# Performance work log

Measured on AMD Instinct MI355X. Metric: run time of the kernel, lower is better.

## Reference

```python
"""Two-layer hybrid bidirectional encoder trunk.

Layer l (macaron, Conformer style):
  x = x + 1/2 * SwiGLU_1(RMSNorm(x))
  x = x + Mixer_l(RMSNorm(x))
  x = x + 1/2 * SwiGLU_2(RMSNorm(x))
Even layers: Mixer = [chunked gMLP spatial gating (A) | differential attention (B)]
  as parallel head groups behind one combined input projection and one output projection.
Odd layers:  Mixer = [multi-head latent attention (C) | GQA with 2-D axial rotary (D)]
  as parallel head groups behind one combined input projection and one output projection.
Input  x: (BATCH, SEQ, D_MODEL) float32.  Output: (BATCH, SEQ, D_MODEL).
"""
import jax, jax.numpy as jnp
from jax import lax
import numpy as np

D_MODEL = 1024
BATCH = 2
SEQ = 8192
DEPTH = 2

BLOCK_Q = 128
ROPE_THETA = 10000.0
GRID_W = 64
EPS = 1e-6
D_FF = 2816
N_EVEN = (DEPTH + 1) // 2
N_ODD = DEPTH // 2
GMLP_GROUPS = 8
GMLP_GROUP_DIM = 64
GMLP_CHUNK = 128
GMLP_WIDTH = GMLP_GROUPS * GMLP_GROUP_DIM
DIFF_HEADS = 4
DIFF_D = 64
DIFF_V = 2 * DIFF_D
MLA_HEADS = 8
MLA_Q_RANK = 256
MLA_KV_RANK = 128
MLA_NOPE = 64
MLA_ROPE = 32
MLA_V = 64
GQA_Q_HEADS = 8
GQA_KV_HEADS = 2
GQA_GROUP = GQA_Q_HEADS // GQA_KV_HEADS
GQA_DIM = 64

EVEN_IN = 2 * GMLP_WIDTH + 2 * DIFF_HEADS * 2 * DIFF_D + DIFF_HEADS * DIFF_V
EVEN_OUT = GMLP_WIDTH + DIFF_HEADS * DIFF_V
ODD_IN = (MLA_Q_RANK + MLA_KV_RANK + MLA_ROPE
          + GQA_Q_HEADS * GQA_DIM + 2 * GQA_KV_HEADS * GQA_DIM)
ODD_OUT = MLA_HEADS * MLA_V + GQA_Q_HEADS * GQA_DIM


def rmsnorm(x, g):
    xf = x.astype(jnp.float32)
    y = xf * lax.rsqrt(jnp.mean(xf * xf, axis=-1, keepdims=True) + EPS)
    return (y * g.astype(jnp.float32)).astype(x.dtype)


def rope_angles(pos, dim):
    inv = ROPE_THETA ** (-jnp.arange(0, dim, 2, dtype=jnp.float32) / dim)
    ang = pos.astype(jnp.float32)[:, None] * inv[None, :]
    return jnp.cos(ang), jnp.sin(ang)


def apply_rope(x, cos, sin):
    shape = (cos.shape[0],) + (1,) * (x.ndim - 3) + (cos.shape[-1],)
    c = cos.reshape(shape)
    s = sin.reshape(shape)
    xf = x.astype(jnp.float32)
    x1, x2 = jnp.split(xf, 2, axis=-1)
    return jnp.concatenate([x1 * c - x2 * s, x1 * s + x2 * c], axis=-1).astype(x.dtype)


def axial_rope(x, row_cs, col_cs):
    half = x.shape[-1] // 2
    return jnp.concatenate([apply_rope(x[..., :half], *row_cs),
                            apply_rope(x[..., half:], *col_cs)], axis=-1)


def to_blocks(t):
    b, s = t.shape[:2]
    t = t.reshape((b, s // BLOCK_Q, BLOCK_Q) + t.shape[2:])
    return jnp.moveaxis(t, 1, 0)


def from_blocks(t):
    t = jnp.moveaxis(t, 0, 1)
    return t.reshape((t.shape[0], t.shape[1] * t.shape[2]) + t.shape[3:])


def gqa_attention(q, k, v):
    scale = q.shape[-1] ** -0.5

    def blk(qb):
        s = jnp.einsum('bqhgd,bshd->bhgqs', qb, k).astype(jnp.float32) * scale
        p = jax.nn.softmax(s, axis=-1).astype(v.dtype)
        return jnp.einsum('bhgqs,bshe->bqhge', p, v)

    return from_blocks(lax.map(blk, to_blocks(q)))


def swiglu(h, w_gu, w_down):
    g, u = jnp.split(h @ w_gu, 2, axis=-1)
    return (jax.nn.silu(g) * u) @ w_down


def mixer_gmlp(u, v, sgu_norm, w_s, b_s):
    b, s, _ = v.shape
    vc = v.reshape(b, s // GMLP_CHUNK, GMLP_CHUNK, GMLP_GROUPS, GMLP_GROUP_DIM)
    vc = rmsnorm(vc, sgu_norm)
    mixed = jnp.einsum('gij,bcjgd->bcigd', w_s, vc) + b_s.T[:, :, None]
    return u * mixed.reshape(b, s, GMLP_WIDTH)


def mixer_diff(q, k, v, q_norm, k_norm, lam_q1, lam_k1, lam_q2, lam_k2,
               sub_norm, lam_init, cos, sin):
    b, s = q.shape[:2]
    q = apply_rope(rmsnorm(q, q_norm), cos, sin)
    k = apply_rope(rmsnorm(k, k_norm), cos, sin)
    f32 = jnp.float32
    lam = (jnp.exp(jnp.sum(lam_q1.astype(f32) * lam_k1.astype(f32)))
           - jnp.exp(jnp.sum(lam_q2.astype(f32) * lam_k2.astype(f32))) + lam_init)
    scale = DIFF_D ** -0.5

    def blk(qb):
        sc = jnp.einsum('bqhmd,bshmd->bhmqs', qb, k).astype(f32) * scale
        p = jax.nn.softmax(sc, axis=-1)
        w = (p[:, :, 0] - lam * p[:, :, 1]).astype(v.dtype)
        return jnp.einsum('bhqs,bshe->bqhe', w, v)

    o = from_blocks(lax.map(blk, to_blocks(q)))
    o = rmsnorm(o, sub_norm) * (1.0 - lam_init)
    return o.reshape(b, s, DIFF_HEADS * DIFF_V)


def setup_inputs(seed: int = 0) -> dict:
    key = jax.random.key(seed)
    ks = iter(jax.random.split(key, 40))
    f32 = jnp.float32

    def w(shape, fan_in):
        return jax.random.normal(next(ks), shape, f32) * (fan_in ** -0.5)

    def gain(shape):
        return 1.0 + 0.02 * jax.random.normal(next(ks), shape, f32)

    def small(shape, scale):
        return scale * jax.random.normal(next(ks), shape, f32)

    d = D_MODEL
    return {
        "x": jax.random.normal(next(ks), (BATCH, SEQ, d), f32),
        "ffn1_norm": gain((DEPTH, d)),
        "ffn1_w_gu": w((DEPTH, d, 2 * D_FF), d),
        "ffn1_w_down": w((DEPTH, D_FF, d), D_FF),
        "ffn2_norm": gain((DEPTH, d)),
        "ffn2_w_gu": w((DEPTH, d, 2 * D_FF), d),
        "ffn2_w_down": w((DEPTH, D_FF, d), D_FF),
        "ev_norm": gain((N_EVEN, d)),
        "ev_w_in": w((N_EVEN, d, EVEN_IN), d),
        "ev_sgu_norm": gain((N_EVEN, GMLP_GROUPS, GMLP_GROUP_DIM)),
        "ev_w_s": w((N_EVEN, GMLP_GROUPS, GMLP_CHUNK, GMLP_CHUNK), GMLP_CHUNK),
        "ev_b_s": gain((N_EVEN, GMLP_GROUPS, GMLP_CHUNK)),
        "ev_q_norm": gain((N_EVEN, DIFF_D)),
        "ev_k_norm": gain((N_EVEN, DIFF_D)),
        "ev_lam_q1": small((N_EVEN, DIFF_D), 0.1),
        "ev_lam_k1": small((N_EVEN, DIFF_D), 0.1),
        "ev_lam_q2": small((N_EVEN, DIFF_D), 0.1),
        "ev_lam_k2": small((N_EVEN, DIFF_D), 0.1),
        "ev_sub_norm": gain((N_EVEN, DIFF_V)),
        "ev_w_out": w((N_EVEN, EVEN_OUT, d), EVEN_OUT),
        "od_norm": gain((N_ODD, d)),
        "od_w_in": w((N_ODD, d, ODD_IN), d),
        "od_cq_norm": gain((N_ODD, MLA_Q_RANK)),
        "od_ckv_norm": gain((N_ODD, MLA_KV_RANK)),
        "od_w_uq": w((N_ODD, MLA_Q_RANK, MLA_HEADS * (MLA_NOPE + MLA_ROPE)), MLA_Q_RANK),
        "od_w_ukv": w((N_ODD, MLA_KV_RANK, MLA_HEADS * (MLA_NOPE + MLA_V)), MLA_KV_RANK),
        "od_mla_q_norm": gain((N_ODD, MLA_NOPE + MLA_ROPE)),
        "od_mla_k_norm": gain((N_ODD, MLA_NOPE + MLA_ROPE)),
        "od_gqa_q_norm": gain((N_ODD, GQA_DIM)),
        "od_gqa_k_norm": gain((N_ODD, GQA_DIM)),
        "od_w_out": w((N_ODD, ODD_OUT, d), ODD_OUT),
    }


def reference(x, ffn1_norm, ffn1_w_gu, ffn1_w_down, ffn2_norm, ffn2_w_gu, ffn2_w_down,
              ev_norm, ev_w_in, ev_sgu_norm, ev_w_s, ev_b_s, ev_q_norm, ev_k_norm,
              ev_lam_q1, ev_lam_k1, ev_lam_q2, ev_lam_k2, ev_sub_norm, ev_w_out,
              od_norm, od_w_in, od_cq_norm, od_ckv_norm, od_w_uq, od_w_ukv,
              od_mla_q_norm, od_mla_k_norm, od_gqa_q_norm, od_gqa_k_norm, od_w_out):
    b, s, _ = x.shape
    rows = s // GRID_W
    pos = jnp.arange(s, dtype=jnp.int32)
    row_idx = jnp.repeat(jnp.arange(rows, dtype=jnp.int32), GRID_W)
    col_idx = jnp.tile(jnp.arange(GRID_W, dtype=jnp.int32), rows)
    cs_full = rope_angles(pos, DIFF_D)
    cs_mla = rope_angles(pos, MLA_ROPE)
    cs_row = rope_angles(row_idx, GQA_DIM // 2)
    cs_col = rope_angles(col_idx, GQA_DIM // 2)

    for l in range(DEPTH):
        x = x + 0.5 * swiglu(rmsnorm(x, ffn1_norm[l]), ffn1_w_gu[l], ffn1_w_down[l])
        if l % 2 == 0:
            i = l // 2
            proj = rmsnorm(x, ev_norm[i]) @ ev_w_in[i]
            a_uv, bq, bk, bv = jnp.split(
                proj, [2 * GMLP_WIDTH, 2 * GMLP_WIDTH + 2 * DIFF_HEADS * DIFF_D,
                       2 * GMLP_WIDTH + 4 * DIFF_HEADS * DIFF_D], axis=-1)
            u, v = jnp.split(jax.nn.gelu(a_uv), 2, axis=-1)
            out_a = mixer_gmlp(u, v, ev_sgu_norm[i], ev_w_s[i], ev_b_s[i])
            lam_init = 0.8 - 0.6 * float(np.exp(-0.3 * l))
            out_b = mixer_diff(
                bq.reshape(b, s, DIFF_HEADS, 2, DIFF_D),
                bk.reshape(b, s, DIFF_HEADS, 2, DIFF_D),
                bv.reshape(b, s, DIFF_HEADS, DIFF_V),
                ev_q_norm[i], ev_k_norm[i], ev_lam_q1[i], ev_lam_k1[i],
                ev_lam_q2[i], ev_lam_k2[i], ev_sub_norm[i], lam_init, *cs_full)
            mix = jnp.concatenate([out_a, out_b], axis=-1) @ ev_w_out[i]
        else:
            i = l // 2
            proj = rmsnorm(x, od_norm[i]) @ od_w_in[i]
            o1 = MLA_Q_RANK
            o2 = o1 + MLA_KV_RANK
            o3 = o2 + MLA_ROPE
            o4 = o3 + GQA_Q_HEADS * GQA_DIM
            o5 = o4 + GQA_KV_HEADS * GQA_DIM
            c_q, c_kv, k_pe, gq, gk, gv = jnp.split(proj, [o1, o2, o3, o4, o5], axis=-1)
            q = (rmsnorm(c_q, od_cq_norm[i]) @ od_w_uq[i]).reshape(
                b, s, MLA_HEADS, MLA_NOPE + MLA_ROPE)
            kv = (rmsnorm(c_kv, od_ckv_norm[i]) @ od_w_ukv[i]).reshape(
                b, s, MLA_HEADS, MLA_NOPE + MLA_V)
            k_nope, v_c = jnp.split(kv, [MLA_NOPE], axis=-1)
            k = jnp.concatenate(
                [k_nope, jnp.broadcast_to(k_pe[:, :, None, :], (b, s, MLA_HEADS, MLA_ROPE))],
                axis=-1)
            q = rmsnorm(q, od_mla_q_norm[i])
            k = rmsnorm(k, od_mla_k_norm[i])
            q = jnp.concatenate([q[..., :MLA_NOPE], apply_rope(q[..., MLA_NOPE:], *cs_mla)], axis=-1)
            k = jnp.concatenate([k[..., :MLA_NOPE], apply_rope(k[..., MLA_NOPE:], *cs_mla)], axis=-1)
            out_c = gqa_attention(q[:, :, :, None, :], k, v_c).reshape(b, s, MLA_HEADS * MLA_V)
            qd = rmsnorm(gq.reshape(b, s, GQA_KV_HEADS, GQA_GROUP, GQA_DIM), od_gqa_q_norm[i])
            kd = rmsnorm(gk.reshape(b, s, GQA_KV_HEADS, GQA_DIM), od_gqa_k_norm[i])
            vd = gv.reshape(b, s, GQA_KV_HEADS, GQA_DIM)
            qd = axial_rope(qd, cs_row, cs_col)
            kd = axial_rope(kd, cs_row, cs_col)
            out_d = gqa_attention(qd, kd, vd).reshape(b, s, GQA_Q_HEADS * GQA_DIM)
            mix = jnp.concatenate([out_c, out_d], axis=-1) @ od_w_out[i]
        x = x + mix
        x = x + 0.5 * swiglu(rmsnorm(x, ffn2_norm[l]), ffn2_w_gu[l], ffn2_w_down[l])
    return x
```

## Files before the change

### kernel.hip

```cpp
#include <hip/hip_runtime.h>
#include <hip/hip_cooperative_groups.h>
#include <stdint.h>
#include <stdio.h>
#include <type_traits>
namespace cg = cooperative_groups;

typedef unsigned short bf16_t;
typedef __attribute__((ext_vector_type(8))) short bf16x8;
typedef __attribute__((ext_vector_type(16))) float f32x16;
typedef __attribute__((ext_vector_type(4))) float f32x4;
typedef __attribute__((ext_vector_type(4))) unsigned u32x4;
typedef __attribute__((ext_vector_type(2))) unsigned u32x2;
typedef float f32x2_t __attribute__((ext_vector_type(2)));
typedef __bf16 bf16x2_t __attribute__((ext_vector_type(2)));

constexpr int T = 16384, S = 8192, DM = 1024, DFF = 2816;
constexpr float EPS = 1e-6f;
constexpr float LOG2E = 1.4426950408889634f;

constexpr size_t O_CTL = 0;
constexpr size_t O_COS64 = 16384;
constexpr size_t O_SIN64 = O_COS64 + (size_t)8192 * 32 * 4;
constexpr size_t O_COS32 = O_SIN64 + (size_t)8192 * 32 * 4;
constexpr size_t O_SIN32 = O_COS32 + (size_t)8192 * 16 * 4;
// ... 866 lines not shown
#pragma unroll
            for (int e = 0; e < 8; ++e) ss += v[bj][e] * v[bj][e];
          ss = grp_sum(ss);
          if (fq == 0) ssq2[(unsigned)tok * 8 + gi] = ss;
          bf16_t* dst = (gi < 4) ? cq + (unsigned)tok * 256 + gi * 64 + 8 * fq : ckv + (unsigned)tok * 128 + (gi - 4) * 64 + 8 * fq;
          st8_bf16(dst, v[0]); st8_bf16(dst + 32, v[1]);
        } else if (gi == 6) {
          float* dst = kpe + (unsigned)tok * 32 + 8 * fq;
          *(f32x4*)dst = (f32x4){v[0][0], v[0][1], v[0][2], v[0][3]}; *(f32x4*)(dst + 4) = (f32x4){v[0][4], v[0][5], v[0][6], v[0][7]};
        } else if (gi < 17) {
          const bool isq = gi < 15; const float* gn = isq ? gq_norm : gk_norm;
          float ss = 0.f;
#pragma unroll
          for (int bj = 0; bj < 2; ++bj)
#pragma unroll
            for (int e = 0; e < 8; ++e) ss += v[bj][e] * v[bj][e];
          const float rn = rsqrtf(grp_sum(ss) * (1.f / 64.f) + EPS) * (isq ? 0.125f * LOG2E : 1.f);
          float kk = 0.f;
#pragma unroll
          for (int bj = 0; bj < 2; ++bj) {
            const unsigned ao = (unsigned)(bj == 0 ? (pos >> 6) : (pos & 63)) * 16 + 8 * (fq & 1);
            const f32x4 c0 = *(const f32x4*)(cos32 + ao), c1 = *(const f32x4*)(cos32 + ao + 4), s0 = *(const f32x4*)(sin32 + ao), s1 = *(const f32x4*)(sin32 + ao + 4);
#pragma unroll
            for (int e = 0; e < 8; ++e) {
              const float own = v[bj][e] * rn * gn[32 * bj + 8 * fq + e];
              const float oth = lane32_partner(own, lane);
              const float cc = e < 4 ? c0[e & 3] : c1[e & 3], sn = e < 4 ? s0[e & 3] : s1[e & 3];
              v[bj][e] = (fq < 2) ? own * cc - oth * sn : oth * sn + own * cc;
              kk += v[bj][e] * v[bj][e];
            }
          }
          bf16_t* dst = isq ? qd + ((unsigned)(bb * 8 + (gi - 7)) * S + pos) * 64 + 8 * fq : kd + ((unsigned)(bb * 2 + (gi - 15)) * S + pos) * 64 + 8 * fq;
          st8_bf16(dst, v[0]); st8_bf16(dst + 32, v[1]);
          if (!isq) kmx_run = fmaxf(kmx_run, grp_sum(kk));
        } else {
          bf16_t* dst = vtd + ((unsigned)(bb * 2 + (gi - 17)) * 64 + 8 * fq) * S + pos;
#pragma unroll
          for (int bj = 0; bj < 2; ++bj)
#pragma unroll
            for (int e = 0; e < 8; ++e) dst[(unsigned)(32 * bj + e) * S] = f2bf(v[bj][e]);
        }
        if (m & 1) asm volatile("" ::: "memory");
      }
    }
    if (gi == 15 || gi == 16) wave_atomic_max_pos(kmx_run, kmax2 + 32 + ((u.pm * 256) >> 13) * 2 + (gi - 15));
  }
};

template <int DQK, int DV>
__device__ __forceinline__ void attn_pass(const bf16_t* __restrict__ qh, const bf16_t* __restrict__ kh, const bf16_t* __restrict__ vth, int q0, char* smem, f32x16 (&o)[DV / 32], float kmax) {
  constexpr int KP = (DQK + 8) * 2, VP = 144, KSB = 64 * KP, VSB = DV * VP;
  constexpr int CK = DQK / 8, TKC = 64 * CK, NKC = (TKC + 511) / 512, NVC = DV / 64, NKS = DQK / 16, NEB = DV / 32, NT = S / 64;
  char* sK = smem; char* sV = smem + 2 * KSB;
  int tid = threadIdx.x; asm volatile("" : "+v"(tid));
  const int lane = tid & 63, wid = tid >> 6, r = lane & 31, h = lane >> 5;
  bf16x8 qf[NKS];
  {
    const bf16_t* qrow = qh + (size_t)(q0 + 32 * wid + r) * DQK + 8 * h;
#pragma unroll
    for (int ks = 0; ks < NKS; ++ks) qf[ks] = *(const bf16x8*)(qrow + 16 * ks);
  }
  int klo[NKC], vlo[NVC];
  const bf16_t* vg0 = vth + (size_t)(tid >> 3) * S + (tid & 7) * 8;
  const bool k1 = (TKC % 512 == 0) || (tid < TKC % 512);
#pragma unroll
  for (int j = 0; j < NKC; ++j) { const int c = tid + 512 * j; klo[j] = (c / CK) * KP + (c % CK) * 16; }
#pragma unroll
  for (int j = 0; j < NVC; ++j) { const int c = tid + 512 * j; vlo[j] = (c >> 3) * VP + (c & 7) * 16; }
  u32x4 rk[NKC], rv[NVC], rk1[NKC];
  const int rot = (int)((blockIdx.x >> 3) * 4u) & (NT - 1);
#define LOADK(dst, t) do { _Pragma("unroll") for (int j = 0; j < NKC; ++j) if (j == 0 || k1) dst[j] = *(const u32x4*)(kh + (size_t)(((t) + rot) & (NT - 1)) * 64 * DQK + (size_t)(tid + 512 * j) * 8); } while (0)
#define LOADV(dst, t) do { _Pragma("unroll") for (int j = 0; j < NVC; ++j) dst[j] = *(const u32x4*)(vg0 + (size_t)(64 * j) * S + (size_t)(((t) + rot) & (NT - 1)) * 64); } while (0)
#define STOREK(src, slot) do { _Pragma("unroll") for (int j = 0; j < NKC; ++j) if (j == 0 || k1) *(u32x4*)(sK + (slot) * KSB + klo[j]) = src[j]; } while (0)
#define STOREV(src, slot) do { _Pragma("unroll") for (int j = 0; j < NVC; ++j) *(u32x4*)(sV + (slot) * VSB + vlo[j]) = src[j]; } while (0)
  LOADK(rk, 0); LOADV(rv, 0); LOADK(rk1, 1);
#pragma unroll
  for (int eb = 0; eb < NEB; ++eb)
#pragma unroll
    for (int i = 0; i < 16; ++i) o[eb][i] = 0.f;
  float l_run = 0.f;
  f32x16 negm;
  {
    float qq = 0.f;
#pragma unroll
    for (int ks = 0; ks < NKS; ++ks)
#pragma unroll
      for (int j = 0; j < 8; ++j) { const float t = bf2f((unsigned short)qf[ks][j]); qq += t * t; }
    { auto rr = __builtin_amdgcn_permlane32_swap(__float_as_uint(qq), __float_as_uint(qq), false, false); qq = __uint_as_float(rr[0]) + __uint_as_float(rr[1]); }
    const float mref = sqrtf(qq) * kmax * 1.01f + 0.01f;
#pragma unroll
    for (int i = 0; i < 16; ++i) negm[i] = -mref;
  }
  __syncthreads();
  STOREK(rk, 0); STOREV(rv, 0); STOREK(rk1, 1);
  LOADK(rk, 2); LOADV(rv, 1);
  const int kofs = swz23(r) * KP + 16 * h, vofs = r * VP + 16 * h;
  __syncthreads();
  f32x16 sA, sB;
#define QKT(SD, slot) do { const char* kb0_ = sK + (slot) * KSB + kofs; \
    { const bf16x8 a0 = *(const bf16x8*)(kb0_), a1 = *(const bf16x8*)(kb0_ + 32 * KP); SD##0 = MFMA(a0, qf[0], negm); SD##1 = MFMA(a1, qf[0], negm); } \
    _Pragma("unroll") for (int ks = 1; ks < NKS; ++ks) { const bf16x8 a0 = *(const bf16x8*)(kb0_ + ks * 32), a1 = *(const bf16x8*)(kb0_ + 32 * KP + ks * 32); \
      SD##0 = MFMA(a0, qf[ks], SD##0); SD##1 = MFMA(a1, qf[ks], SD##1); } } while (0)
  f32x16 sA0, sA1, sB0, sB1;
  QKT(sA, 0);
#define STEP(SC, SN, t) do { \
    __syncthreads(); \
    if ((t) + 2 < NT) { STOREK(rk, (t) & 1); } \
    if ((t) + 1 < NT) { STOREV(rv, ((t) + 1) & 1); } \
    if ((t) + 3 < NT) { LOADK(rk, (t) + 3); } \
    if ((t) + 2 < NT) { LOADV(rv, (t) + 2); } \
    if ((t) + 1 < NT) { QKT(SN, ((t) + 1) & 1); } \
    float rsum0 = 0.f, rsum1 = 0.f; \
    _Pragma("unroll") for (int i = 0; i < 16; ++i) { SC##0[i] = fexp2(SC##0[i]); SC##1[i] = fexp2(SC##1[i]); rsum0 += SC##0[i]; rsum1 += SC##1[i]; } \
    l_run += rsum0 + rsum1; \
    bf16x8 pf[2][2]; \
    { u32x4 w; \
      w.x = pk2(SC##0[0], SC##0[1]); w.y = pk2(SC##0[2], SC##0[3]); w.z = pk2(SC##0[4], SC##0[5]); w.w = pk2(SC##0[6], SC##0[7]); pf[0][0] = __builtin_bit_cast(bf16x8, w); \
      w.x = pk2(SC##0[8], SC##0[9]); w.y = pk2(SC##0[10], SC##0[11]); w.z = pk2(SC##0[12], SC##0[13]); w.w = pk2(SC##0[14], SC##0[15]); pf[0][1] = __builtin_bit_cast(bf16x8, w); \
      w.x = pk2(SC##1[0], SC##1[1]); w.y = pk2(SC##1[2], SC##1[3]); w.z = pk2(SC##1[4], SC##1[5]); w.w = pk2(SC##1[6], SC##1[7]); pf[1][0] = __builtin_bit_cast(bf16x8, w); \
      w.x = pk2(SC##1[8], SC##1[9]); w.y = pk2(SC##1[10], SC##1[11]); w.z = pk2(SC##1[12], SC##1[13]); w.w = pk2(SC##1[14], SC##1[15]); pf[1][1] = __builtin_bit_cast(bf16x8, w); } \
    const char* vb0_ = sV + ((t) & 1) * VSB + vofs; \
    _Pragma("unroll") for (int kb = 0; kb < 2; ++kb) \
      _Pragma("unroll") for (int s2 = 0; s2 < 2; ++s2) \
        _Pragma("unroll") for (int eb = 0; eb < NEB; ++eb) { \
          const bf16x8 a = *(const bf16x8*)(vb0_ + eb * 32 * VP + (32 * kb + 16 * s2) * 2); \
          o[eb] = MFMA(a, pf[kb][s2], o[eb]); } \
  } while (0)
#pragma unroll
  for (int ks = 0; ks < NKS; ++ks) asm volatile("" :: "v"(qf[ks]));
#pragma unroll 1
  for (int kt = 0; kt < NT; kt += 2) {
    STEP(sA, sB, kt);
    STEP(sB, sA, kt + 1);
  }
#undef STEP
#undef QKT
#undef LOADK
#undef LOADV
#undef STOREK
#undef STOREV
  float ltot;
  { auto rr = __builtin_amdgcn_permlane32_swap(__float_as_uint(l_run), __float_as_uint(l_run), false, false); ltot = __uint_as_float(rr[0]) + __uint_as_float(rr[1]); }
  const float linv = frcp(ltot);
#pragma unroll
  for (int eb = 0; eb < NEB; ++eb)
#pragma unroll
    for (int i = 0; i < 16; ++i) o[eb][i] *= linv;
}

template <int DQK, int DV>
__device__ __forceinline__ void attn_pass2(const bf16_t* __restrict__ qh, const bf16_t* __restrict__ kh, const bf16_t* __restrict__ vth, int q0, char* smem, f32x16 (&o)[2][DV / 32], float kmax) {
  constexpr int KP = (DQK + 8) * 2, VP = 144, KSB = 64 * KP, VSB = DV * VP;
  constexpr int CK = DQK / 8, TKC = 64 * CK, NKC = (TKC + 511) / 512, NVC = DV / 64, NKS = DQK / 16, NEB = DV / 32, NT = S / 64;
  static_assert(TKC % 512 == 0, "attn_pass2: K tile must be a whole number of 512-thread passes");
  char* sK = smem; char* sV = smem + 2 * KSB;
  int tid = threadIdx.x; asm volatile("" : "+v"(tid));
  const int lane = tid & 63, wid = tid >> 6, r = lane & 31, h = lane >> 5;
  bf16x8 qf[2][NKS];
#pragma unroll
  for (int qb = 0; qb < 2; ++qb) {
    const bf16_t* qrow = qh + (size_t)(q0 + 64 * wid + 32 * qb + r) * DQK + 8 * h;
#pragma unroll
    for (int ks = 0; ks < NKS; ++ks) qf[qb][ks] = *(const bf16x8*)(qrow + 16 * ks);
  }
  int klo[NKC], vlo[NVC];
  const bf16_t* vg0 = vth + (size_t)(tid >> 3) * S + (tid & 7) * 8;
#pragma unroll
  for (int j = 0; j < NKC; ++j) { const int c = tid + 512 * j; klo[j] = (c / CK) * KP + (c % CK) * 16; }
#pragma unroll
  for (int j = 0; j < NVC; ++j) { const int c = tid + 512 * j; vlo[j] = (c >> 3) * VP + (c & 7) * 16; }
  u32x4 rk[NKC], rv[NVC];
  const int rot = (int)((blockIdx.x >> 3) * 4u) & (NT - 1);
#define LOADKV(t) do { \
    _Pragma("unroll") for (int j = 0; j < NKC; ++j) rk[j] = *(const u32x4*)(kh + (size_t)(((t) + rot) & (NT - 1)) * 64 * DQK + (size_t)(tid + 512 * j) * 8); \
    _Pragma("unroll") for (int j = 0; j < NVC; ++j) rv[j] = *(const u32x4*)(vg0 + (size_t)(64 * j) * S + (size_t)(((t) + rot) & (NT - 1)) * 64); } while (0)
#define STOREKV(slot) do { \
    _Pragma("unroll") for (int j = 0; j < NKC; ++j) *(u32x4*)(sK + (slot) * KSB + klo[j]) = rk[j]; \
    _Pragma("unroll") for (int j = 0; j < NVC; ++j) *(u32x4*)(sV + (slot) * VSB + vlo[j]) = rv[j]; } while (0)
  LOADKV(0);
#pragma unroll
  for (int qb = 0; qb < 2; ++qb)
#pragma unroll
    for (int eb = 0; eb < NEB; ++eb)
#pragma unroll
      for (int i = 0; i < 16; ++i) o[qb][eb][i] = 0.f;
  float l_run[2] = {0.f, 0.f}, mref[2];
#pragma unroll
  for (int qb = 0; qb < 2; ++qb) {
    float qq = 0.f;
#pragma unroll
    for (int ks = 0; ks < NKS; ++ks)
#pragma unroll
      for (int j = 0; j < 8; ++j) { const float t = bf2f((unsigned short)qf[qb][ks][j]); qq += t * t; }
    { auto rr = __builtin_amdgcn_permlane32_swap(__float_as_uint(qq), __float_as_uint(qq), false, false); qq = __uint_as_float(rr[0]) + __uint_as_float(rr[1]); }
    mref[qb] = sqrtf(qq) * kmax * 1.01f + 0.01f;
  }
  __syncthreads();
  STOREKV(0);
  LOADKV(1);
  const int kofs = swz23(r) * KP + 16 * h, vofs = r * VP + 16 * h;
#pragma unroll
  for (int qb = 0; qb < 2; ++qb)
#pragma unroll
    for (int ks = 0; ks < NKS; ++ks) asm volatile("" :: "v"(qf[qb][ks]));
#pragma unroll 1
  for (int kt = 0; kt < NT; ++kt) {
    const int cur = kt & 1;
    __syncthreads();
    if (kt + 1 < NT) { STOREKV(cur ^ 1); if (kt + 2 < NT) LOADKV(kt + 2); }
    f32x16 s[2][2];
    const char* kb0 = sK + cur * KSB + kofs;
#pragma unroll
    for (int ks = 0; ks < NKS; ++ks) {
      const bf16x8 a0 = *(const bf16x8*)(kb0 + ks * 32), a1 = *(const bf16x8*)(kb0 + 32 * KP + ks * 32);
#pragma unroll
      for (int qb = 0; qb < 2; ++qb) {
        if (ks == 0) {
          f32x16 z;
#pragma unroll
          for (int i = 0; i < 16; ++i) z[i] = -mref[qb];
          s[qb][0] = MFMA(a0, qf[qb][0], z); s[qb][1] = MFMA(a1, qf[qb][0], z);
        } else { s[qb][0] = MFMA(a0, qf[qb][ks], s[qb][0]); s[qb][1] = MFMA(a1, qf[qb][ks], s[qb][1]); }
      }
    }
    bf16x8 pf[2][2][2];
#pragma unroll
    for (int qb = 0; qb < 2; ++qb) {
      float rs0 = 0.f, rs1 = 0.f;
#pragma unroll
      for (int i = 0; i < 16; ++i) { s[qb][0][i] = fexp2(s[qb][0][i]); s[qb][1][i] = fexp2(s[qb][1][i]); rs0 += s[qb][0][i]; rs1 += s[qb][1][i]; }
      l_run[qb] += rs0 + rs1;
#pragma unroll
      for (int kb = 0; kb < 2; ++kb)
#pragma unroll
        for (int s2 = 0; s2 < 2; ++s2) {
          u32x4 w;
          w.x = pk2(s[qb][kb][8 * s2 + 0], s[qb][kb][8 * s2 + 1]); w.y = pk2(s[qb][kb][8 * s2 + 2], s[qb][kb][8 * s2 + 3]);
          w.z = pk2(s[qb][kb][8 * s2 + 4], s[qb][kb][8 * s2 + 5]); w.w = pk2(s[qb][kb][8 * s2 + 6], s[qb][kb][8 * s2 + 7]);
          pf[qb][kb][s2] = __builtin_bit_cast(bf16x8, w);
        }
    }
    const char* vb0 = sV + cur * VSB + vofs;
#pragma unroll
    for (int kb = 0; kb < 2; ++kb)
#pragma unroll
      for (int s2 = 0; s2 < 2; ++s2)
#pragma unroll
        for (int eb = 0; eb < NEB; ++eb) {
          const bf16x8 a = *(const bf16x8*)(vb0 + eb * 32 * VP + (32 * kb + 16 * s2) * 2);
#pragma unroll
          for (int qb = 0; qb < 2; ++qb) o[qb][eb] = MFMA(a, pf[qb][kb][s2], o[qb][eb]);
        }
  }
#undef LOADKV
#undef STOREKV
#pragma unroll
  for (int qb = 0; qb < 2; ++qb) {
    float ltot;
    { auto rr = __builtin_amdgcn_permlane32_swap(__float_as_uint(l_run[qb]), __float_as_uint(l_run[qb]), false, false); ltot = __uint_as_float(rr[0]) + __uint_as_float(rr[1]); }
    const float linv = frcp(ltot);
#pragma unroll
    for (int eb = 0; eb < NEB; ++eb)
#pragma unroll
      for (int i = 0; i < 16; ++i) o[qb][eb][i] *= linv;
  }
}

__device__ __forceinline__ void store_o64(bf16_t* dst, const f32x16 (&o)[2], int h) {
#pragma unroll
  for (int eb = 0; eb < 2; ++eb)
#pragma unroll
    for (int i4 = 0; i4 < 4; ++i4) { u32x2 w; w.x = pk2(o[eb][4 * i4], o[eb][4 * i4 + 1]); w.y = pk2(o[eb][4 * i4 + 2], o[eb][4 * i4 + 3]); *(u32x2*)(dst + 32 * eb + 8 * i4 + 4 * h) = w; }
}

__device__ __forceinline__ int srccol(int mapid, int b) {
  if (mapid >= 5) { const int pn = b >> 3, bj = (b >> 2) & 1, wc = b & 3; return srccol(mapid == 5 ? 0 : 2, 2 * (4 * pn + wc) + bj); }
  if (mapid == 0) return 32 * b;
  if (mapid == 1) { const int pn = b >> 3, w = b & 7; return ((w >> 2) ? 2816 : 0) + 128 * pn + 32 * (w & 3); }
  if (mapid == 2) { if (b < 13) return 32 * b; if (b == 13) return -1; if (b < 38) return 416 + 32 * (b - 14); return -1; }
  const int hd = b >> 2, sub = b & 3; return sub < 3 ? hd * 96 + 32 * sub : -1;
}
__device__ __forceinline__ unsigned pk2h(float lo, float hi) { typedef _Float16 h2_t __attribute__((ext_vector_type(2))); const h2_t v = {(_Float16)lo, (_Float16)hi}; return __builtin_bit_cast(unsigned, v); }
template <int KB, bool F16 = false>
__device__ __forceinline__ void conv_matrix(const float* __restrict__ src, int ldsrc, int K, bf16_t* __restrict__ dst, int nblk, int mapid, const float* __restrict__ gain, float* tile, int wb = -1, int wn = 0) {
  if (wb < 0) { wb = blockIdx.x; wn = gridDim.x; }
  const int kblks = K / KB, nunits = (nblk >> 1) * kblks; int tid = threadIdx.x; asm volatile("" : "+v"(tid));
#pragma unroll 1
  for (int u = wb; u < nunits; u += wn) {
    const int nb = u / kblks, kb = u % kblks;
    const int c = tid & 63, kr = tid >> 6;
    const int sc = srccol(mapid, nb * 2 + (c >> 5));
    float v[KB / 8];
    if (sc >= 0) {
      const float* sp = src + (size_t)(kb * KB + kr) * ldsrc + sc + (c & 31);
#pragma unroll
      for (int p = 0; p < KB / 8; ++p) v[p] = sp[(size_t)(p * 8) * ldsrc];
      if (gain) {
#pragma unroll
        for (int p = 0; p < KB / 8; ++p) v[p] *= gain[kb * KB + p * 8 + kr];
      }
    } else {
#pragma unroll
      for (int p = 0; p < KB / 8; ++p) v[p] = 0.f;
    }
    __syncthreads();
#pragma unroll
    for (int p = 0; p < KB / 8; ++p) tile[(p * 8 + kr) * 65 + c] = v[p];
    __syncthreads();
    const int nr = tid >> 3, kc = tid & 7;
#pragma unroll
    for (int q = 0; q < KB / 64; ++q) {
      const float* tp = tile + (q * 64 + kc * 8) * 65 + nr;
      u32x4 w;
      if constexpr (F16) { w.x = pk2h(tp[0], tp[65]); w.y = pk2h(tp[130], tp[195]); w.z = pk2h(tp[260], tp[325]); w.w = pk2h(tp[390], tp[455]); }
      else { w.x = pk2(tp[0], tp[65]); w.y = pk2(tp[130], tp[195]); w.z = pk2(tp[260], tp[325]); w.w = pk2(tp[390], tp[455]); }
      *(u32x4*)(dst + (size_t)(nb * 64 + nr) * K + kb * KB + q * 64 + kc * 8) = w;
    }
  }
}

#define XB_TMO      128
#define XB_XCNT(j)  (256  + 64 * (j))
#define XB_XSUB(j)  (1280 + 64 * (j))
#define XB_XGEN(j)  (2304 + 64 * (j))
#define XB_TOP      3328
#define XB_TOPGEN   3392
#define XCD_BAR_WORDS 3456
#define XB_SPIN_CAP (1u << 18)
#define LAS __attribute__((address_space(3)))
__device__ __forceinline__ unsigned xb_ld(unsigned* p)              { return __hip_atomic_load(p, __ATOMIC_RELAXED, __HIP_MEMORY_SCOPE_AGENT); }
__device__ __forceinline__ unsigned xb_add(unsigned* p, unsigned v) { return __hip_atomic_fetch_add(p, v, __ATOMIC_RELAXED, __HIP_MEMORY_SCOPE_AGENT); }
__device__ __forceinline__ unsigned xb_xcc_id() { return (unsigned)__builtin_amdgcn_s_getreg((3 << 11) | 20) & 0xFu; }
#define XB_SPIN(cond, bar) do { unsigned _sp = 0; while (cond) { __builtin_amdgcn_s_sleep(1); \
    if ((++_sp & 255u) == 0u) { if (xb_ld(&(bar)[XB_TMO])) break; if (_sp > XB_SPIN_CAP) { atomicAdd(&(bar)[XB_TMO], 1u); break; } } } } while (0)
struct XcdBarrier { unsigned* bar; unsigned x; volatile LAS unsigned* st; };
__device__ __forceinline__ XcdBarrier xcd_barrier_post(unsigned* bar, volatile LAS unsigned* st) {
    XcdBarrier b; b.bar = bar; b.x = xb_xcc_id(); b.st = st;
    if (threadIdx.x == 0) (void)xb_add(&bar[XB_XCNT(b.x)], 1u);
    return b;
}
__device__ __forceinline__ void xcd_barrier_complete(unsigned* bar, unsigned x, unsigned& nloc, unsigned& nx) {
    const unsigned G = gridDim.x * gridDim.y * gridDim.z;
    unsigned sum, cnt, mine, sp = 0u;
    for (;;) {
        sum = 0u; cnt = 0u; mine = 0u;
#pragma unroll
        for (unsigned j = 0; j < 16; ++j) { const unsigned c = xb_ld(&bar[XB_XCNT(j)]); sum += c; cnt += (c > 0u) ? 1u : 0u; mine = (j == x) ? c : mine; }
        if (sum == G) break;
        __builtin_amdgcn_s_sleep(1);
        if ((++sp & 255u) == 0u) { if (xb_ld(&bar[XB_TMO])) break; if (sp > XB_SPIN_CAP) { atomicAdd(&bar[XB_TMO], 1u); break; } }
    }
    nloc = mine > 0u ? mine : 1u; nx = cnt > 0u ? cnt : 1u;
}
__device__ __forceinline__ void xcd_barrier(const XcdBarrier& b) {
    asm volatile("s_waitcnt vmcnt(0)" ::: "memory");
    __syncthreads();
    if (threadIdx.x == 0) {
        unsigned* bar = b.bar;
        __builtin_amdgcn_s_waitcnt(0);
        unsigned nloc = b.st[0], nx = b.st[1];
        if (nloc == 0u) { xcd_barrier_complete(bar, b.x, nloc, nx); b.st[0] = nloc; b.st[1] = nx; }
        const unsigned old = xb_add(&bar[XB_XSUB(b.x)], 1u);
        const unsigned gen = old / nloc;
        if (old + 1u == (gen + 1u) * nloc) {
            __builtin_amdgcn_fence(__ATOMIC_RELEASE, "agent");
            asm volatile("s_waitcnt vmcnt(0)" ::: "memory");
            const unsigned og = xb_add(&bar[XB_TOP], 1u);
            const unsigned tg = og / nx;
            if (og + 1u == (tg + 1u) * nx) xb_add(&bar[XB_TOPGEN], 1u);
            else XB_SPIN(xb_ld(&bar[XB_TOPGEN]) == tg, bar);
            __builtin_amdgcn_fence(__ATOMIC_ACQUIRE, "agent");
            xb_add(&bar[XB_XGEN(b.x)], 1u);
            asm volatile("s_waitcnt vmcnt(0)" ::: "memory");
        } else {
            XB_SPIN(xb_ld(&bar[XB_XGEN(b.x)]) == gen, bar);
            __builtin_amdgcn_fence(__ATOMIC_ACQUIRE, "agent");
            asm volatile("s_waitcnt vmcnt(0)" ::: "memory");
        }
    }
    __syncthreads();
}

__global__ void __launch_bounds__(512, 2) mega_fwd(Params p_arg) {
  typedef const __attribute__((address_space(4))) Params* KParamsPtr;
  KParamsPtr pptr = (KParamsPtr)__builtin_amdgcn_kernarg_segment_ptr(); asm volatile("" : "+s"(pptr));
  const __attribute__((address_space(4))) Params& p = *pptr;
  __shared__ __attribute__((aligned(16))) char smem[147456 + 16];
  cg::grid_group grid = cg::this_grid();
  if (p.flags) grid.sync();
  if (threadIdx.x == 0) { *(volatile LAS unsigned*)(smem + 147456) = 0u; *(volatile LAS unsigned*)(smem + 147460) = 0u; }
  __syncthreads();
  const XcdBarrier xbar = xcd_barrier_post((unsigned*)(p.ws + O_CTL), (volatile LAS unsigned*)(smem + 147456));
  char* ws = p.ws;
  float* cos64 = (float*)(ws + O_COS64); float* sin64 = (float*)(ws + O_SIN64);
  float* cos32 = (float*)(ws + O_COS32); float* sin32 = (float*)(ws + O_SIN32);
  float* ssq = (float*)(ws + O_SSQ); float* ssq2 = (float*)(ws + O_SSQ2); float* kpe = (float*)(ws + O_KPE);
  bf16_t* xb = (bf16_t*)(ws + O_XB); bf16_t* hbuf = (bf16_t*)(ws + O_H); bf16_t* mix = (bf16_t*)p.out; _Float16* x16 = (_Float16*)(ws + O_X16);
  const int G = gridDim.x;

  {
    float* tile = (float*)smem;
    const bool defer = (G == 256);
    for (int l = 0; l < (defer ? 1 : 2); ++l) {
      conv_matrix<256, true>(p.ffn1_w_gu + (size_t)l * 1024 * 5632, 5632, 1024, (bf16_t*)(ws + O_WGU + (size_t)(2 * l) * SZ_WGU), 176, 1, p.ffn1_norm + l * 1024, tile);
      conv_matrix<256, true>(p.ffn2_w_gu + (size_t)l * 1024 * 5632, 5632, 1024, (bf16_t*)(ws + O_WGU + (size_t)(2 * l + 1) * SZ_WGU), 176, 1, p.ffn2_norm + l * 1024, tile);
      conv_matrix<256>(p.ffn1_w_down + (size_t)l * 2816 * 1024, 1024, 2816, (bf16_t*)(ws + O_WDN + (size_t)(2 * l) * SZ_WDN), 32, 0, nullptr, tile);
      conv_matrix<256>(p.ffn2_w_down + (size_t)l * 2816 * 1024, 1024, 2816, (bf16_t*)(ws + O_WDN + (size_t)(2 * l + 1) * SZ_WDN), 32, 0, nullptr, tile);
    }
    conv_matrix<256, true>(p.ev_w_in, 2560, 1024, (bf16_t*)(ws + O_WEVIN), 80, 5, p.ev_norm, tile);
    conv_matrix<256>(p.ev_w_out, 1024, 1024, (bf16_t*)(ws + O_WEVOUT), 32, 0, nullptr, tile);
    if (!defer) {
      conv_matrix<256, true>(p.od_w_in, 1184, 1024, (bf16_t*)(ws + O_WODIN), 40, 6, p.od_norm, tile);
      conv_matrix<256>(p.od_w_uq, 768, 256, (bf16_t*)(ws + O_WUQ), 32, 3, p.od_cq_norm, tile);
      conv_matrix<128>(p.od_w_ukv, 1024, 128, (bf16_t*)(ws + O_WUKV), 32, 0, p.od_ckv_norm, tile);
      conv_matrix<256>(p.od_w_out, 1024, 1024, (bf16_t*)(ws + O_WODOUT), 32, 0, nullptr, tile);
    }
    int tid = threadIdx.x; asm volatile("" : "+v"(tid));
    const int lane = tid & 63, wid = tid >> 6;
    const int gt = blockIdx.x * 512 + tid, nth = G * 512;
    { bf16_t* wss = (bf16_t*)(ws + O_WSS);
      for (int i = gt; i < 8 * 128 * 128 / 4; i += nth) { const f32x4 v = *(const f32x4*)(p.ev_w_s + (size_t)i * 4); u32x2 w; w.x = pk2(v[0], v[1]); w.y = pk2(v[2], v[3]); *(u32x2*)(wss + (size_t)i * 4) = w; } }
    for (int i = gt; i < 8192 * 32; i += nth) {
      const int pp = i >> 5, d = i & 31; const float inv = (float)exp2(-(double)d * (13.287712379549449 / 32.0)); const float ang = (float)pp * inv;
      cos64[i] = (float)cos((double)ang); sin64[i] = (float)sin((double)ang);
    }
    for (int i = gt; i < 8192 * 16; i += nth) {
      const int pp = i >> 4, d = i & 15; const float inv = (float)exp2(-(double)d * (13.287712379549449 / 16.0)); const float ang = (float)pp * inv;
      cos32[i] = (float)cos((double)ang); sin32[i] = (float)sin((double)ang);
    }
    for (int row = blockIdx.x * 8 + wid; row < T; row += G * 8) {
      const float* xr = p.x + (size_t)row * DM + lane * 16; float ss = 0.f; u32x4 w0, w1;
      const f32x4 a = *(const f32x4*)(xr), b = *(const f32x4*)(xr + 4), c = *(const f32x4*)(xr + 8), d = *(const f32x4*)(xr + 12);
      ss = (a[0] * a[0] + a[1] * a[1] + a[2] * a[2] + a[3] * a[3]) + (b[0] * b[0] + b[1] * b[1] + b[2] * b[2] + b[3] * b[3]) + (c[0] * c[0] + c[1] * c[1] + c[2] * c[2] + c[3] * c[3]) + (d[0] * d[0] + d[1] * d[1] + d[2] * d[2] + d[3] * d[3]);
      w0.x = pk2(a[0], a[1]); w0.y = pk2(a[2], a[3]); w0.z = pk2(b[0], b[1]); w0.w = pk2(b[2], b[3]);
      w1.x = pk2(c[0], c[1]); w1.y = pk2(c[2], c[3]); w1.z = pk2(d[0], d[1]); w1.w = pk2(d[2], d[3]);
      { typedef _Float16 h8_t __attribute__((ext_vector_type(8))); typedef float f8_t __attribute__((ext_vector_type(8)));
        const f8_t f0 = {a[0], a[1], a[2], a[3], b[0], b[1], b[2], b[3]}, f1 = {c[0], c[1], c[2], c[3], d[0], d[1], d[2], d[3]};
        *(h8_t*)(x16 + (size_t)row * DM + lane * 16) = __builtin_convertvector(f0, h8_t); *(h8_t*)(x16 + (size_t)row * DM + lane * 16 + 8) = __builtin_convertvector(f1, h8_t); }
      ss += __shfl_xor(ss, 1); ss += __shfl_xor(ss, 2);
      if ((lane & 3) == 0) ssq[(size_t)row * 16 + (lane >> 2)] = ss;
    }
  }
  xcd_barrier(xbar);

  auto layer_body = [&](auto LC) __attribute__((always_inline)) {
    constexpr int l = decltype(LC)::value;
    { pg8::Gemm g{(const bf16_t*)x16, (const bf16_t*)(ws + O_WGU + (size_t)(2 * l) * SZ_WGU), T, 5632, 1024}; pg8::StaticOrder so; so.init(T, 5632, (int)gridDim.x, (int)blockIdx.x); EpiGU8 e{ssq, hbuf};
      pg8::gemm_phase<EpiGU8, pg8::StaticOrder, true, true, true>((PG8_LAS unsigned char*)smem, g, so, e); }
    if constexpr (l == 0) {
      if (G == 256 && blockIdx.x >= 128) {
        float* tile = (float*)smem; const int wb = (int)blockIdx.x - 128;
        conv_matrix<256, true>(p.ffn1_w_gu + (size_t)1024 * 5632, 5632, 1024, (bf16_t*)(ws + O_WGU + (size_t)2 * SZ_WGU), 176, 1, p.ffn1_norm + 1024, tile, wb, 128);
        conv_matrix<256>(p.ffn1_w_down + (size_t)2816 * 1024, 1024, 2816, (bf16_t*)(ws + O_WDN + (size_t)2 * SZ_WDN), 32, 0, nullptr, tile, wb, 128);
        conv_matrix<256, true>(p.od_w_in, 1184, 1024, (bf16_t*)(ws + O_WODIN), 40, 6, p.od_norm, tile, wb, 128);
        conv_matrix<256>(p.od_w_uq, 768, 256, (bf16_t*)(ws + O_WUQ), 32, 3, p.od_cq_norm, tile, wb, 128);
        conv_matrix<128>(p.od_w_ukv, 1024, 128, (bf16_t*)(ws + O_WUKV), 32, 0, p.od_ckv_norm, tile, wb, 128);
      }
    }
    xcd_barrier(xbar);
    { pg8::Gemm g{hbuf, (const bf16_t*)(ws + O_WDN + (size_t)(2 * l) * SZ_WDN), T, 1024, 2816}; pg8::StaticOrder so; so.init(T, 1024, (int)gridDim.x, (int)blockIdx.x); EpiRes8 e{x16, p.out, xb, ssq, 0.5f, 1};
      pg8::gemm_phase<EpiRes8, pg8::StaticOrder, false, true>((PG8_LAS unsigned char*)smem, g, so, e); }
    xcd_barrier(xbar);
    if constexpr (l == 0) {
      bf16_t* ub = (bf16_t*)(ws + O_U); bf16_t* vt = (bf16_t*)(ws + O_VT); bf16_t* qb = (bf16_t*)(ws + O_QB); bf16_t* kb = (bf16_t*)(ws + O_KB); bf16_t* vtb = (bf16_t*)(ws + O_VTB);
      { pg8::Gemm g{(const bf16_t*)x16, (const bf16_t*)(ws + O_WEVIN), T, 2560, 1024}; pg8::StaticOrder so; so.init(T, 2560, (int)gridDim.x, (int)blockIdx.x);
        EpiEvIn8 e{ssq, p.ev_sgu_norm, p.ev_q_norm, p.ev_k_norm, cos64, sin64, ub, vt, qb, kb, vtb, (unsigned*)(ws + O_KMAX)};
        pg8::gemm_phase<EpiEvIn8, pg8::StaticOrder, true, true, true>((PG8_LAS unsigned char*)smem, g, so, e); }
      xcd_barrier(xbar);
      { EpiGmlp e{p.ev_b_s, ub, mix}; gemm_phase<false, 1>((const bf16_t*)(ws + O_WSS), 128, 1, vt, 128, 128, smem, e); }
      {
        float d1 = 0.f, d2 = 0.f;
        for (int i = 0; i < 64; ++i) { d1 += p.ev_lam_q1[i] * p.ev_lam_k1[i]; d2 += p.ev_lam_q2[i] * p.ev_lam_k2[i]; }
        const float lam_init = 0.2f, lam = expf(d1) - expf(d2) + lam_init;
        int tid = threadIdx.x; asm volatile("" : "+v"(tid));
        const int lane = tid & 63, wid = tid >> 6, r = lane & 31, h = lane >> 5;
        const unsigned* kmx = (const unsigned*)(ws + O_KMAX);
#pragma unroll 1
        for (int u = blockIdx.x; u < 256; u += G) {
          const int bh = u & 7, qt = u >> 3, bb = bh >> 2, hd = bh & 3;
          const bf16_t* vth = vtb + (size_t)(bb * 4 + hd) * 128 * S;
          f32x16 o[4];
          const int tok = bb * S + qt * 256 + 32 * wid + r;
          bf16_t* dst = mix + (size_t)tok * DM + 512 + hd * 128;
          attn_pass<64, 128>(qb + (size_t)(bb * 8 + hd * 2) * S * 64, kb + (size_t)(bb * 8 + hd * 2) * S * 64, vth, qt * 256, smem, o, kmax_of(kmx, bb * 8 + hd * 2));
#pragma unroll
          for (int eb = 0; eb < 4; ++eb)
#pragma unroll
            for (int i4 = 0; i4 < 4; ++i4) { u32x2 w; w.x = pk2(o[eb][4 * i4], o[eb][4 * i4 + 1]); w.y = pk2(o[eb][4 * i4 + 2], o[eb][4 * i4 + 3]); *(u32x2*)(dst + 32 * eb + 8 * i4 + 4 * h) = w; }
          attn_pass<64, 128>(qb + (size_t)(bb * 8 + hd * 2 + 1) * S * 64, kb + (size_t)(bb * 8 + hd * 2 + 1) * S * 64, vth, qt * 256, smem, o, kmax_of(kmx, bb * 8 + hd * 2 + 1));
          float ss = 0.f;
#pragma unroll
          for (int eb = 0; eb < 4; ++eb)
#pragma unroll
            for (int i4 = 0; i4 < 4; ++i4) {
              const u32x2 w = *(const volatile u32x2*)(dst + 32 * eb + 8 * i4 + 4 * h);
              const float a0 = __builtin_bit_cast(float, w.x << 16), a1 = __builtin_bit_cast(float, w.x & 0xffff0000u);
              const float a2 = __builtin_bit_cast(float, w.y << 16), a3 = __builtin_bit_cast(float, w.y & 0xffff0000u);
              o[eb][4 * i4] = a0 - lam * o[eb][4 * i4]; o[eb][4 * i4 + 1] = a1 - lam * o[eb][4 * i4 + 1];
              o[eb][4 * i4 + 2] = a2 - lam * o[eb][4 * i4 + 2]; o[eb][4 * i4 + 3] = a3 - lam * o[eb][4 * i4 + 3];
              ss += (o[eb][4 * i4] * o[eb][4 * i4] + o[eb][4 * i4 + 1] * o[eb][4 * i4 + 1]) + (o[eb][4 * i4 + 2] * o[eb][4 * i4 + 2] + o[eb][4 * i4 + 3] * o[eb][4 * i4 + 3]);
            }
          ss += __shfl_xor(ss, 32);
          const float rn = rsqrtf(ss * (1.f / 128.f) + EPS) * (1.f - lam_init);
#pragma unroll
          for (int eb = 0; eb < 4; ++eb)
#pragma unroll
            for (int i4 = 0; i4 < 4; ++i4) {
              float v[4];
#pragma unroll
              for (int c = 0; c < 4; ++c) v[c] = o[eb][4 * i4 + c] * rn * p.ev_sub_norm[32 * eb + 8 * i4 + 4 * h + c];
              u32x2 w; w.x = pk2(v[0], v[1]); w.y = pk2(v[2], v[3]);
              *(u32x2*)(dst + 32 * eb + 8 * i4 + 4 * h) = w;
            }
        }
      }
      xcd_barrier(xbar);
      { pg8::Gemm g{mix, (const bf16_t*)(ws + O_WEVOUT), T, 1024, 1024}; pg8::StaticOrder so; so.init(T, 1024, (int)gridDim.x, (int)blockIdx.x); EpiRes8 e{x16, p.out, xb, ssq, 1.0f, 1};
        pg8::gemm_phase<EpiRes8, pg8::StaticOrder, false, true>((PG8_LAS unsigned char*)smem, g, so, e); }
      xcd_barrier(xbar);
    } else {
      bf16_t* cq = (bf16_t*)(ws + O_CQ); bf16_t* ckv = (bf16_t*)(ws + O_CKV); bf16_t* qc = (bf16_t*)(ws + O_QC); bf16_t* kc = (bf16_t*)(ws + O_KC);
      bf16_t* vtc = (bf16_t*)(ws + O_VTC); bf16_t* qd = (bf16_t*)(ws + O_QD); bf16_t* kd = (bf16_t*)(ws + O_KD); bf16_t* vtd = (bf16_t*)(ws + O_VTD);
      { pg8::Gemm g{(const bf16_t*)x16, (const bf16_t*)(ws + O_WODIN), T, 1280, 1024}; pg8::StaticOrder so; so.init(T, 1280, (int)gridDim.x, (int)blockIdx.x);
        EpiOdIn8 e{ssq, p.od_gqa_q_norm, p.od_gqa_k_norm, cos32, sin32, cq, ckv, ssq2, kpe, qd, kd, vtd, (unsigned*)(ws + O_KMAX)};
        pg8::gemm_phase<EpiOdIn8, pg8::StaticOrder, true, true, true, true>((PG8_LAS unsigned char*)smem, g, so, e); }
      xcd_barrier(xbar);
      { EpiUq e{ssq2, p.od_mla_q_norm, cos32, sin32, qc}; gemm_phase<true, 0>((const bf16_t*)(ws + O_WUQ), 256, 4, cq, 256, 256, smem, e); }
      { EpiUkv e{ssq2, p.od_mla_k_norm, kpe, cos32, sin32, kc, vtc, (unsigned*)(ws + O_KMAX)}; gemm_phase<false, 0>((const bf16_t*)(ws + O_WUKV), 128, 4, ckv, 128, 128, smem, e); }
      xcd_barrier(xbar);
      {
        int tid = threadIdx.x; asm volatile("" : "+v"(tid));
        const int lane = tid & 63, wid = tid >> 6, r = lane & 31, h = lane >> 5;
        const unsigned* kmx = (const unsigned*)(ws + O_KMAX);
#pragma unroll 1
        for (int u = blockIdx.x; u < 768; u += G) {
          if (u < 512) {
            f32x16 o[2];
            const int bh = u & 15, qt = u >> 4, bb = bh >> 3, hh = bh & 7;
            const int tok = bb * S + qt * 256 + 32 * wid + r;
            attn_pass<96, 64>(qc + (size_t)(bb * 8 + hh) * S * 96, kc + (size_t)(bb * 8 + hh) * S * 96, vtc + (size_t)(bb * 8 + hh) * 64 * S, qt * 256, smem, o, kmax_of(kmx, 16 + bb * 8 + hh));
            store_o64(mix + (size_t)tok * DM + hh * 64, o, h);
          } else {
            f32x16 o2[2][2];
            const int uu = u - 512, bh = uu & 15, qt = uu >> 4, bb = bh >> 3, hh = bh & 7, kvh = hh >> 2;
            attn_pass2<64, 64>(qd + (size_t)(bb * 8 + hh) * S * 64, kd + (size_t)(bb * 2 + kvh) * S * 64, vtd + (size_t)(bb * 2 + kvh) * 64 * S, qt * 512, smem, o2, kmax_of(kmx, 32 + bb * 2 + kvh));
#pragma unroll
            for (int qb = 0; qb < 2; ++qb) {
              const int tok = bb * S + qt * 512 + 64 * wid + 32 * qb + r;
              store_o64(mix + (size_t)tok * DM + 512 + hh * 64, o2[qb], h);
            }
          }
        }
      }
      xcd_barrier(xbar);
      { pg8::Gemm g{mix, (const bf16_t*)(ws + O_WODOUT), T, 1024, 1024}; pg8::StaticOrder so; so.init(T, 1024, (int)gridDim.x, (int)blockIdx.x); EpiRes8 e{x16, p.out, xb, ssq, 1.0f, 1};
        pg8::gemm_phase<EpiRes8, pg8::StaticOrder, false, true>((PG8_LAS unsigned char*)smem, g, so, e); }
      xcd_barrier(xbar);
    }
    { pg8::Gemm g{(const bf16_t*)x16, (const bf16_t*)(ws + O_WGU + (size_t)(2 * l + 1) * SZ_WGU), T, 5632, 1024}; pg8::StaticOrder so; so.init(T, 5632, (int)gridDim.x, (int)blockIdx.x); EpiGU8 e{ssq, hbuf};
      pg8::gemm_phase<EpiGU8, pg8::StaticOrder, true, true, true>((PG8_LAS unsigned char*)smem, g, so, e); }
    if constexpr (l == 0) {
      if (G == 256 && blockIdx.x >= 128) {
        float* tile = (float*)smem; const int wb = (int)blockIdx.x - 128;
        conv_matrix<256, true>(p.ffn2_w_gu + (size_t)1024 * 5632, 5632, 1024, (bf16_t*)(ws + O_WGU + (size_t)3 * SZ_WGU), 176, 1, p.ffn2_norm + 1024, tile, wb, 128);
        conv_matrix<256>(p.ffn2_w_down + (size_t)2816 * 1024, 1024, 2816, (bf16_t*)(ws + O_WDN + (size_t)3 * SZ_WDN), 32, 0, nullptr, tile, wb, 128);
        conv_matrix<256>(p.od_w_out, 1024, 1024, (bf16_t*)(ws + O_WODOUT), 32, 0, nullptr, tile, wb, 128);
      }
    }
    xcd_barrier(xbar);
    { pg8::Gemm g{hbuf, (const bf16_t*)(ws + O_WDN + (size_t)(2 * l + 1) * SZ_WDN), T, 1024, 2816}; pg8::StaticOrder so; so.init(T, 1024, (int)gridDim.x, (int)blockIdx.x); EpiRes8 e{x16, p.out, xb, ssq, 0.5f, l == 0 ? 1 : 0};
      pg8::gemm_phase<EpiRes8, pg8::StaticOrder, false, true>((PG8_LAS unsigned char*)smem, g, so, e); }
    if (l == 0) xcd_barrier(xbar);
  };
  layer_body(std::integral_constant<int, 0>{});
  layer_body(std::integral_constant<int, 1>{});
}

extern "C" void kernel_launch(void* const* d_in, const int* in_sizes, int n_in, void* d_out, int out_size, void* d_ws, size_t ws_size, hipStream_t stream) {
  static int grid_blocks = 0;
  if (!grid_blocks) {
    int dev = 0, cus = 0, per_cu = 0;
    hipGetDevice(&dev);
    hipDeviceGetAttribute(&cus, hipDeviceAttributeMultiprocessorCount, dev);
    hipOccupancyMaxActiveBlocksPerMultiprocessor(&per_cu, mega_fwd, 512, 0);
    if (per_cu > 1) per_cu = 1;
    if (per_cu < 1) per_cu = 1;
    grid_blocks = cus * per_cu;
  }
  Params p{};
  const float** pp = (const float**)&p;
  for (int i = 0; i < 31; ++i) pp[i] = (const float*)d_in[i];
  p.out = (float*)d_out; p.ws = (char*)d_ws;
  hipMemsetAsync(d_ws, 0, 16384, stream);
  void* args[] = {&p};
  hipError_t e = hipLaunchCooperativeKernel((void*)mega_fwd, dim3(grid_blocks), dim3(512), args, 0, stream);
  if (e != hipSuccess) fprintf(stderr, "cooperative launch failed: %s (grid %d)\n", hipGetErrorString(e), grid_blocks);
}
```

Baseline: 2.501 ms.

## Route MLA attention through 512-row attn_pass2 and restructure its softmax/PV loop

The MLA branch (DQK=96) now uses the two-query-block attn_pass2 path with 512 query rows per work unit instead of attn_pass with 256, so each loaded K/V tile serves twice as many queries. This halves the odd-layer attention work units from 768 to 512. To allow DQK=96, attn_pass2 now handles a partial final K-load pass by predicating on thread id. The K-tile start rotation across blocks is removed, the max-reference subtraction moves from the MFMA accumulator init into the exp2 argument, and a sched_barrier is added. P packing is also interleaved with the PV MFMAs, which lowers live registers but adds register pressure from the doubled query tile.

Result: no change. 2.495 ms (-0.2%).

```diff
diff --git a/kernel.hip b/kernel.hip
--- a/kernel.hip
+++ b/kernel.hip
@@ -1042,7 +1042,6 @@
 __device__ __forceinline__ void attn_pass2(const bf16_t* __restrict__ qh, const bf16_t* __restrict__ kh, const bf16_t* __restrict__ vth, int q0, char* smem, f32x16 (&o)[2][DV / 32], float kmax) {
   constexpr int KP = (DQK + 8) * 2, VP = 144, KSB = 64 * KP, VSB = DV * VP;
   constexpr int CK = DQK / 8, TKC = 64 * CK, NKC = (TKC + 511) / 512, NVC = DV / 64, NKS = DQK / 16, NEB = DV / 32, NT = S / 64;
-  static_assert(TKC % 512 == 0, "attn_pass2: K tile must be a whole number of 512-thread passes");
   char* sK = smem; char* sV = smem + 2 * KSB;
   int tid = threadIdx.x; asm volatile("" : "+v"(tid));
   const int lane = tid & 63, wid = tid >> 6, r = lane & 31, h = lane >> 5;
@@ -1060,12 +1059,12 @@
 #pragma unroll
   for (int j = 0; j < NVC; ++j) { const int c = tid + 512 * j; vlo[j] = (c >> 3) * VP + (c & 7) * 16; }
   u32x4 rk[NKC], rv[NVC];
-  const int rot = (int)((blockIdx.x >> 3) * 4u) & (NT - 1);
+  const bool k1 = (TKC % 512 == 0) || (tid < TKC % 512);
 #define LOADKV(t) do { \
-    _Pragma("unroll") for (int j = 0; j < NKC; ++j) rk[j] = *(const u32x4*)(kh + (size_t)(((t) + rot) & (NT - 1)) * 64 * DQK + (size_t)(tid + 512 * j) * 8); \
-    _Pragma("unroll") for (int j = 0; j < NVC; ++j) rv[j] = *(const u32x4*)(vg0 + (size_t)(64 * j) * S + (size_t)(((t) + rot) & (NT - 1)) * 64); } while (0)
+    _Pragma("unroll") for (int j = 0; j < NKC; ++j) if (j + 1 < NKC || k1) rk[j] = *(const u32x4*)(kh + (size_t)(t) * 64 * DQK + (size_t)(tid + 512 * j) * 8); \
+    _Pragma("unroll") for (int j = 0; j < NVC; ++j) rv[j] = *(const u32x4*)(vg0 + (size_t)(64 * j) * S + (size_t)(t) * 64); } while (0)
 #define STOREKV(slot) do { \
-    _Pragma("unroll") for (int j = 0; j < NKC; ++j) *(u32x4*)(sK + (slot) * KSB + klo[j]) = rk[j]; \
+    _Pragma("unroll") for (int j = 0; j < NKC; ++j) if (j + 1 < NKC || k1) *(u32x4*)(sK + (slot) * KSB + klo[j]) = rk[j]; \
     _Pragma("unroll") for (int j = 0; j < NVC; ++j) *(u32x4*)(sV + (slot) * VSB + vlo[j]) = rv[j]; } while (0)
   LOADKV(0);
 #pragma unroll
@@ -1108,39 +1107,39 @@
         if (ks == 0) {
           f32x16 z;
 #pragma unroll
-          for (int i = 0; i < 16; ++i) z[i] = -mref[qb];
+          for (int i = 0; i < 16; ++i) z[i] = 0.f;
           s[qb][0] = MFMA(a0, qf[qb][0], z); s[qb][1] = MFMA(a1, qf[qb][0], z);
         } else { s[qb][0] = MFMA(a0, qf[qb][ks], s[qb][0]); s[qb][1] = MFMA(a1, qf[qb][ks], s[qb][1]); }
       }
     }
-    bf16x8 pf[2][2][2];
+    __builtin_amdgcn_sched_barrier(0);
 #pragma unroll
     for (int qb = 0; qb < 2; ++qb) {
       float rs0 = 0.f, rs1 = 0.f;
 #pragma unroll
-      for (int i = 0; i < 16; ++i) { s[qb][0][i] = fexp2(s[qb][0][i]); s[qb][1][i] = fexp2(s[qb][1][i]); rs0 += s[qb][0][i]; rs1 += s[qb][1][i]; }
+      for (int i = 0; i < 16; ++i) { s[qb][0][i] = fexp2(s[qb][0][i] - mref[qb]); s[qb][1][i] = fexp2(s[qb][1][i] - mref[qb]); rs0 += s[qb][0][i]; rs1 += s[qb][1][i]; }
       l_run[qb] += rs0 + rs1;
-#pragma unroll
-      for (int kb = 0; kb < 2; ++kb)
-#pragma unroll
-        for (int s2 = 0; s2 < 2; ++s2) {
+    }
+    const char* vb0 = sV + cur * VSB + vofs;
+#pragma unroll
+    for (int kb = 0; kb < 2; ++kb)
+#pragma unroll
+      for (int s2 = 0; s2 < 2; ++s2) {
+        bf16x8 pq[2];
+#pragma unroll
+        for (int qb = 0; qb < 2; ++qb) {
           u32x4 w;
           w.x = pk2(s[qb][kb][8 * s2 + 0], s[qb][kb][8 * s2 + 1]); w.y = pk2(s[qb][kb][8 * s2 + 2], s[qb][kb][8 * s2 + 3]);
           w.z = pk2(s[qb][kb][8 * s2 + 4], s[qb][kb][8 * s2 + 5]); w.w = pk2(s[qb][kb][8 * s2 + 6], s[qb][kb][8 * s2 + 7]);
-          pf[qb][kb][s2] = __builtin_bit_cast(bf16x8, w);
+          pq[qb] = __builtin_bit_cast(bf16x8, w);
         }
-    }
-    const char* vb0 = sV + cur * VSB + vofs;
-#pragma unroll
-    for (int kb = 0; kb < 2; ++kb)
-#pragma unroll
-      for (int s2 = 0; s2 < 2; ++s2)
 #pragma unroll
         for (int eb = 0; eb < NEB; ++eb) {
           const bf16x8 a = *(const bf16x8*)(vb0 + eb * 32 * VP + (32 * kb + 16 * s2) * 2);
 #pragma unroll
-          for (int qb = 0; qb < 2; ++qb) o[qb][eb] = MFMA(a, pf[qb][kb][s2], o[qb][eb]);
+          for (int qb = 0; qb < 2; ++qb) o[qb][eb] = MFMA(a, pq[qb], o[qb][eb]);
         }
+      }
   }
 #undef LOADKV
 #undef STOREKV
@@ -1423,16 +1422,19 @@
         const int lane = tid & 63, wid = tid >> 6, r = lane & 31, h = lane >> 5;
         const unsigned* kmx = (const unsigned*)(ws + O_KMAX);
 #pragma unroll 1
-        for (int u = blockIdx.x; u < 768; u += G) {
-          if (u < 512) {
-            f32x16 o[2];
+        for (int u = blockIdx.x; u < 512; u += G) {
+          if (u < 256) {
+            f32x16 o2[2][2];
             const int bh = u & 15, qt = u >> 4, bb = bh >> 3, hh = bh & 7;
-            const int tok = bb * S + qt * 256 + 32 * wid + r;
-            attn_pass<96, 64>(qc + (size_t)(bb * 8 + hh) * S * 96, kc + (size_t)(bb * 8 + hh) * S * 96, vtc + (size_t)(bb * 8 + hh) * 64 * S, qt * 256, smem, o, kmax_of(kmx, 16 + bb * 8 + hh));
-            store_o64(mix + (size_t)tok * DM + hh * 64, o, h);
+            attn_pass2<96, 64>(qc + (size_t)(bb * 8 + hh) * S * 96, kc + (size_t)(bb * 8 + hh) * S * 96, vtc + (size_t)(bb * 8 + hh) * 64 * S, qt * 512, smem, o2, kmax_of(kmx, 16 + bb * 8 + hh));
+#pragma unroll
+            for (int qb = 0; qb < 2; ++qb) {
+              const int tok = bb * S + qt * 512 + 64 * wid + 32 * qb + r;
+              store_o64(mix + (size_t)tok * DM + hh * 64, o2[qb], h);
+            }
           } else {
             f32x16 o2[2][2];
-            const int uu = u - 512, bh = uu & 15, qt = uu >> 4, bb = bh >> 3, hh = bh & 7, kvh = hh >> 2;
+            const int uu = u - 256, bh = uu & 15, qt = uu >> 4, bb = bh >> 3, hh = bh & 7, kvh = hh >> 2;
             attn_pass2<64, 64>(qd + (size_t)(bb * 8 + hh) * S * 64, kd + (size_t)(bb * 2 + kvh) * S * 64, vtd + (size_t)(bb * 2 + kvh) * 64 * S, qt * 512, smem, o2, kmax_of(kmx, 32 + bb * 2 + kvh));
 #pragma unroll
             for (int qb = 0; qb < 2; ++qb) {
```
